# Performance work log

Measured on AMD Instinct MI355X. Metric: run time of the kernel, lower is better.

## Reference

```python
"""Hybrid streaming-encoder layer: parallel gated branches (Griffin-style merge).

Inputs:  x   (BATCH, SEQ, D_MODEL) float32 residual stream
         mem (BATCH, MEM_LEN, D_MODEL) float32 fixed memory tokens
         per-layer parameters stacked on a leading DEPTH axis.
Output:  (BATCH, SEQ, D_MODEL) float32.

Per layer: h = RMSNorm(x); one combined input projection of h feeds three
branches -- forgetting attention (FoX), an S5 complex-diagonal state-space layer
(+GLU) and a 4-head cross-attention into mem. Each branch output is multiplied
by a SiLU gate of its own width, projected to D_MODEL, the three projections
are merged with per-channel sigmoid gates computed from h, followed by one
output projection and a residual add. A final RMSNorm closes the trunk.
"""
import math
import jax, jax.numpy as jnp
from jax import lax
import numpy as np

D_MODEL = 1024
BATCH = 4
SEQ = 8192
DEPTH = 1

MEM_LEN = 256
EPS = 1e-6
NEG = -1e30

FOX_HEAD_DIM = 64
D_FOX = 3 * D_MODEL // 4
FOX_HEADS = D_FOX // FOX_HEAD_DIM
Q_BLOCK = 128

D_S5 = 3 * D_MODEL // 4
S5_GROUP = 16
S5_GROUPS = D_S5 // S5_GROUP
S5_STATE = 64

D_MEM = D_MODEL // 2
MEM_HEADS = 4
MEM_HEAD_DIM = D_MEM // MEM_HEADS

N_BRANCH = 3
IN_SIZES = (D_FOX, D_FOX, D_FOX, FOX_HEADS, D_FOX,
            D_S5, D_S5,
            D_MEM, D_MEM,
            N_BRANCH * D_MODEL)
N_IN = sum(IN_SIZES)


def rms_norm(x, g):
    xf = x.astype(jnp.float32)
    y = xf * lax.rsqrt(jnp.mean(xf * xf, axis=-1, keepdims=True) + EPS)
    return (y * g.astype(jnp.float32)).astype(x.dtype)


def split_cols(z):
    offs = np.cumsum(np.array(IN_SIZES))[:-1].tolist()
    return jnp.split(z, offs, axis=-1)


def forgetting_attention(q, k, v, log_f):
    """q,k,v: (B,L,H,Dh); log_f: (B,L,H) float32 log forget gates.
    logit[t,s] = q_t.k_s/sqrt(Dh) + F_t - F_s for s<=t, F = cumsum(log_f)."""
    Bn, L, H, Dh = q.shape
    nb = L // Q_BLOCK
    F = jnp.cumsum(log_f, axis=1).transpose(0, 2, 1)
    kh = k.astype(jnp.float32).transpose(0, 2, 1, 3)
    vh = v.astype(jnp.float32).transpose(0, 2, 1, 3)
    qb = (q.astype(jnp.float32) * (Dh ** -0.5)).reshape(Bn, nb, Q_BLOCK, H, Dh).transpose(1, 0, 3, 2, 4)
    Fq = F.reshape(Bn, H, nb, Q_BLOCK).transpose(2, 0, 1, 3)
    starts = jnp.arange(nb, dtype=jnp.int32) * Q_BLOCK
    key_pos = jnp.arange(L, dtype=jnp.int32)

    def block(args):
        qi, Fi, s0 = args
        s = jnp.einsum('bhqd,bhkd->bhqk', qi, kh)
        s = s + Fi[..., None] - F[:, :, None, :]
        qpos = s0 + jnp.arange(Q_BLOCK, dtype=jnp.int32)
        s = jnp.where(key_pos[None, :] <= qpos[:, None], s, NEG)
        p = jax.nn.softmax(s, axis=-1)
        return jnp.einsum('bhqk,bhkd->bhqd', p, vh)

    out = lax.map(block, (qb, Fq, starts))
    return out.transpose(1, 0, 3, 2, 4).reshape(Bn, L, H * Dh).astype(q.dtype)


def s5_ssm(u, lam_re, lam_im, log_step, b_re, b_im, c_re, c_im, d_skip):
    """u: (B,L,D_S5). Groups of S5_GROUP channels drive a complex diagonal state
    of size S5_STATE (MIMO). ZOH discretisation; y = Re(C h) + D*u."""
    Bn, L, _ = u.shape
    f32 = jnp.float32
    uf = u.astype(f32).reshape(Bn, L, S5_GROUPS, S5_GROUP)
    step = jnp.exp(log_step.astype(f32))[:, None]
    lr, li = lam_re.astype(f32), lam_im.astype(f32)
    mag = jnp.exp(lr * step)
    ab_re, ab_im = mag * jnp.cos(li * step), mag * jnp.sin(li * step)
    den = lr * lr + li * li
    nr, ni = ab_re - 1.0, ab_im
    f_re = (nr * lr + ni * li) / den
    f_im = (ni * lr - nr * li) / den
    br, bi = b_re.astype(f32), b_im.astype(f32)
    bb_re = f_re[..., None] * br - f_im[..., None] * bi
    bb_im = f_re[..., None] * bi + f_im[..., None] * br
    x_re = jnp.einsum('gph,blgh->blgp', bb_re, uf)
    x_im = jnp.einsum('gph,blgh->blgp', bb_im, uf)
    a_re = jnp.broadcast_to(ab_re[None, None], (1, L, S5_GROUPS, S5_STATE))
    a_im = jnp.broadcast_to(ab_im[None, None], (1, L, S5_GROUPS, S5_STATE))

    def combine(e1, e2):
        a1r, a1i, b1r, b1i = e1
        a2r, a2i, b2r, b2i = e2
        return (a2r * a1r - a2i * a1i,
                a2r * a1i + a2i * a1r,
                a2r * b1r - a2i * b1i + b2r,
                a2r * b1i + a2i * b1r + b2i)

    _, _, h_re, h_im = lax.associative_scan(combine, (a_re, a_im, x_re, x_im), axis=1)
    y = (jnp.einsum('ghp,blgp->blgh', c_re.astype(f32), h_re)
         - jnp.einsum('ghp,blgp->blgh', c_im.astype(f32), h_im))
    y = y + d_skip.astype(f32).reshape(S5_GROUPS, S5_GROUP) * uf
    return y.reshape(Bn, L, D_S5).astype(u.dtype)


def memory_attention(q, mk, mv):
    """q: (B,L,Hm,Dm); mk,mv: (B,M,Hm,Dm)."""
    Bn, L = q.shape[:2]
    s = jnp.einsum('blhd,bmhd->bhlm', q.astype(jnp.float32), mk.astype(jnp.float32)) * (MEM_HEAD_DIM ** -0.5)
    p = jax.nn.softmax(s, axis=-1)
    o = jnp.einsum('bhlm,bmhd->blhd', p, mv.astype(jnp.float32))
    return o.reshape(Bn, L, D_MEM).astype(q.dtype)


def setup_inputs(seed: int = 0) -> dict:
    key = jax.random.key(seed)
    ks = jax.random.split(key, 24)
    f32 = jnp.float32
    nrm = lambda k, shape, scale: jax.random.normal(k, shape, f32) * scale
    x = nrm(ks[0], (BATCH, SEQ, D_MODEL), 1.0)
    mem = nrm(ks[1], (BATCH, MEM_LEN, D_MODEL), 1.0)
    g_norm = 1.0 + nrm(ks[2], (DEPTH, D_MODEL), 0.02)
    g_mem_norm = 1.0 + nrm(ks[3], (DEPTH, D_MODEL), 0.02)
    g_final = 1.0 + nrm(ks[4], (D_MODEL,), 0.02)
    w_in = nrm(ks[5], (DEPTH, D_MODEL, N_IN), D_MODEL ** -0.5)
    b_forget = jax.random.uniform(ks[6], (DEPTH, FOX_HEADS), f32, 1.0, 4.0)
    b_merge = nrm(ks[7], (DEPTH, N_BRANCH * D_MODEL), 0.01)
    w_mem_kv = nrm(ks[8], (DEPTH, D_MODEL, 2 * D_MEM), D_MODEL ** -0.5)
    lam_re = -0.5 + nrm(ks[9], (DEPTH, S5_GROUPS, S5_STATE), 0.01)
    lam_im = (math.pi * jnp.arange(S5_STATE, dtype=f32))[None, None, :] + nrm(ks[10], (DEPTH, S5_GROUPS, S5_STATE), 0.01)
    log_step = jax.random.uniform(ks[11], (DEPTH, S5_GROUPS), f32, math.log(1e-3), math.log(1e-1))
    s5_b_re = nrm(ks[12], (DEPTH, S5_GROUPS, S5_STATE, S5_GROUP), (2 * S5_GROUP) ** -0.5)
    s5_b_im = nrm(ks[13], (DEPTH, S5_GROUPS, S5_STATE, S5_GROUP), (2 * S5_GROUP) ** -0.5)
    s5_c_re = nrm(ks[14], (DEPTH, S5_GROUPS, S5_GROUP, S5_STATE), (2 * S5_STATE) ** -0.5)
    s5_c_im = nrm(ks[15], (DEPTH, S5_GROUPS, S5_GROUP, S5_STATE), (2 * S5_STATE) ** -0.5)
    s5_d = nrm(ks[16], (DEPTH, D_S5), 1.0)
    w_glu = nrm(ks[17], (DEPTH, D_S5, D_S5), D_S5 ** -0.5)
    b_glu = nrm(ks[18], (DEPTH, D_S5), 0.01)
    w_proj_fox = nrm(ks[19], (DEPTH, D_FOX, D_MODEL), D_FOX ** -0.5)
    w_proj_s5 = nrm(ks[20], (DEPTH, D_S5, D_MODEL), D_S5 ** -0.5)
    w_proj_mem = nrm(ks[21], (DEPTH, D_MEM, D_MODEL), D_MEM ** -0.5)
    w_out = nrm(ks[22], (DEPTH, D_MODEL, D_MODEL), D_MODEL ** -0.5)
    return {"x": x, "mem": mem, "g_norm": g_norm, "g_mem_norm": g_mem_norm, "g_final": g_final,
            "w_in": w_in, "b_forget": b_forget, "b_merge": b_merge, "w_mem_kv": w_mem_kv,
            "lam_re": lam_re, "lam_im": lam_im, "log_step": log_step,
            "s5_b_re": s5_b_re, "s5_b_im": s5_b_im, "s5_c_re": s5_c_re, "s5_c_im": s5_c_im,
            "s5_d": s5_d, "w_glu": w_glu, "b_glu": b_glu,
            "w_proj_fox": w_proj_fox, "w_proj_s5": w_proj_s5, "w_proj_mem": w_proj_mem, "w_out": w_out}


def reference(x, mem, g_norm, g_mem_norm, g_final, w_in, b_forget, b_merge, w_mem_kv,
              lam_re, lam_im, log_step, s5_b_re, s5_b_im, s5_c_re, s5_c_im, s5_d,
              w_glu, b_glu, w_proj_fox, w_proj_s5, w_proj_mem, w_out):
    Bn, L, _ = x.shape
    M = mem.shape[1]
    for l in range(DEPTH):
        h = rms_norm(x, g_norm[l])
        z = h @ w_in[l]
        q, k, v, fl, gf, u, gs, qm, gm, gl = split_cols(z)

        log_f = jax.nn.log_sigmoid(fl.astype(jnp.float32) + b_forget[l].astype(jnp.float32))
        y_fox = forgetting_attention(q.reshape(Bn, L, FOX_HEADS, FOX_HEAD_DIM),
                                     k.reshape(Bn, L, FOX_HEADS, FOX_HEAD_DIM),
                                     v.reshape(Bn, L, FOX_HEADS, FOX_HEAD_DIM), log_f)
        y_fox = y_fox * jax.nn.silu(gf)

        y_s5 = s5_ssm(u, lam_re[l], lam_im[l], log_step[l], s5_b_re[l], s5_b_im[l],
                      s5_c_re[l], s5_c_im[l], s5_d[l])
        y_s5 = jax.nn.gelu(y_s5)
        y_s5 = y_s5 * jax.nn.sigmoid(y_s5 @ w_glu[l] + b_glu[l])
        y_s5 = y_s5 * jax.nn.silu(gs)

        kv = rms_norm(mem, g_mem_norm[l]) @ w_mem_kv[l]
        mk, mv = jnp.split(kv, 2, axis=-1)
        y_mem = memory_attention(qm.reshape(Bn, L, MEM_HEADS, MEM_HEAD_DIM),
                                 mk.reshape(Bn, M, MEM_HEADS, MEM_HEAD_DIM),
                                 mv.reshape(Bn, M, MEM_HEADS, MEM_HEAD_DIM))
        y_mem = y_mem * jax.nn.silu(gm)

        gates = jax.nn.sigmoid(gl + b_merge[l]).reshape(Bn, L, N_BRANCH, D_MODEL)
        merged = (gates[:, :, 0] * (y_fox @ w_proj_fox[l])
                  + gates[:, :, 1] * (y_s5 @ w_proj_s5[l])
                  + gates[:, :, 2] * (y_mem @ w_proj_mem[l]))
        x = x + merged @ w_out[l]
    return rms_norm(x, g_final)
```

## Files before the change

### kernel.hip

```cpp
#include <hip/hip_runtime.h>
#include <hip/hip_cooperative_groups.h>
#include <stdint.h>
#include <stdio.h>
namespace cg = cooperative_groups;

#ifndef COOP
#define COOP 1
#define XCD_MODE 0
#endif

#define DI __device__ __forceinline__
#ifdef ONLY_PHASE
#define PH(n) ((n) == ONLY_PHASE && p.phase_lo <= (n) && (n) <= p.phase_hi)
#else
#define PH(n) (p.phase_lo <= (n) && (n) <= p.phase_hi)
#endif
#define SYNC_BEFORE(n)                                        \
  if (p.phase_lo < (n) && (n) <= p.phase_hi) {                \
    xcd_barrier(xb);                                          \
  }
typedef unsigned short u16;
using bf16x8 = __attribute__((ext_vector_type(8))) short;
using f32x4 = __attribute__((ext_vector_type(4))) float;
using u32x4 = __attribute__((ext_vector_type(4))) unsigned;
using u32x2 = __attribute__((ext_vector_type(2))) unsigned;

constexpr int T_ = 32768, L_ = 8192;
constexpr int LDS_BYTES = 73728;
constexpr int NPHASE = 9;

constexpr size_t MiB = 1u << 20;
constexpr int KLD = 1088;
constexpr size_t OFF_H = 0;
constexpr size_t OFF_Q = 68 * MiB;
constexpr size_t OFF_GF = 116 * MiB;
constexpr size_t OFF_U = 164 * MiB;
constexpr size_t OFF_GS = 212 * MiB;
constexpr size_t OFF_YS5A = 260 * MiB;
constexpr size_t OFF_QM = 308 * MiB;
constexpr size_t OFF_GM = 340 * MiB;
constexpr size_t OFF_MERGED = 372 * MiB;
constexpr size_t OFF_WINT = 440 * MiB;
constexpr size_t OFF_WGLT = 453 * MiB;
constexpr size_t OFF_WKVT = 460 * MiB;
constexpr size_t OFF_WOUTT = 463 * MiB;
constexpr size_t OFF_WPFT = 466 * MiB;
constexpr size_t OFF_WPST = 468 * MiB;
constexpr size_t OFF_WPMT = 470 * MiB;
constexpr size_t OFF_WGLUT = 471 * MiB;
constexpr size_t OFF_MEMN = 473 * MiB;
constexpr size_t OFF_MK = 476 * MiB;
constexpr size_t OFF_MVT = 477 * MiB;
constexpr size_t OFF_LOGF = 478 * MiB;
constexpr size_t OFF_F = 480 * MiB;
constexpr size_t OFF_S5AB = 482 * MiB;
constexpr size_t OFF_S5BB = 483 * MiB;
constexpr size_t OFF_S5S = 484 * MiB;
constexpr size_t OFF_PART = 496 * MiB;
constexpr size_t OFF_GATE = OFF_GS;
constexpr size_t OFF_CTL = 498 * MiB;
constexpr size_t WS_END = 499 * MiB;

struct Params {
  const float *x, *mem, *g_norm, *g_mem_norm, *g_final, *w_in, *b_forget, *b_merge, *w_mem_kv;
  const float *lam_re, *lam_im, *log_step, *b_re, *b_im, *c_re, *c_im, *s5_d, *w_glu, *b_glu;
  const float *w_pf, *w_ps, *w_pm, *w_out;
  float* out;
  char* ws;
  int phase_lo, phase_hi;
};

DI u16 f2bf(float x) { unsigned u = __float_as_uint(x); u += 0x7fffu + ((u >> 16) & 1u); return (u16)(u >> 16); }
DI unsigned pack2(float a, float b) { return (unsigned)f2bf(a) | ((unsigned)f2bf(b) << 16); }
DI float bflo(unsigned v) { return __uint_as_float(v << 16); }
DI float bfhi(unsigned v) { return __uint_as_float(v & 0xffff0000u); }
DI float sigmoidf_(float x) { return 1.f / (1.f + __expf(-x)); }
DI float siluf_(float x) { return x / (1.f + __expf(-x)); }
DI float gelu_tanh(float x) {
  float z = 0.7978845608028654f * (x + 0.044715f * x * x * x);
  float e = __expf(2.f * z);
  float th = 1.f - 2.f / (e + 1.f);
  return 0.5f * x * (1.f + th);
}
DI float wave_sum(float v) {
#pragma unroll
  for (int o = 32; o > 0; o >>= 1) v += __shfl_xor(v, o);
  return v;
}
DI f32x4 mfma16(bf16x8 a, bf16x8 b, f32x4 c) { return __builtin_amdgcn_mfma_f32_16x16x32_bf16(a, b, c, 0, 0, 0); }

template <bool SWAP, int DEPTH = 1>
DI void gemm_core(f32x4 (&acc)[4][4], const u16* __restrict__ A, int lda, const u16* __restrict__ Bt, int ldb, int K, char* smem) {
  const int tid = threadIdx.x, lane = tid & 63, w = tid >> 6, wr = w >> 1, wc = w & 1, l15 = lane & 15, g = lane >> 4;
  const int lrow = tid >> 3, lch = tid & 7;
  const char* ap = (const char*)A;
  const char* bp = (const char*)Bt;
  const unsigned aoff = (unsigned)(lrow * lda + lch * 8) * 2u;
  const unsigned boff = (unsigned)(lrow * ldb + lch * 8) * 2u;
  u32x4 ra0[4], rb0[4], ra1[4], rb1[4];
  const int nk = K >> 6;
#define G_LOAD(RA, RB, KT)                                                        \
  _Pragma("unroll") for (int c = 0; c < 4; ++c) {                                 \
    RA[c] = *(const u32x4*)(ap + ((size_t)c * 64 * lda + (KT) * 128) + aoff);     \
    RB[c] = *(const u32x4*)(bp + ((size_t)c * 64 * ldb + (KT) * 128) + boff);     \
  }
#define G_STORE(RA, RB, BO)                                                       \
  _Pragma("unroll") for (int c = 0; c < 4; ++c) {                                 \
    *(u32x4*)(wbase + (BO) + c * 32 * 128) = RA[c];                               \
    *(u32x4*)(wbase + (BO) + 16384 + c * 32 * 128) = RB[c];                       \
  }
#define G_COMPUTE(BO)                                                             \
  {                                                                               \
    bf16x8 af[2][4], bfr[2][4];                                                   \
    _Pragma("unroll") for (int i = 0; i < 4; ++i) af[0][i] = *(const bf16x8*)(ard0 + (BO) + i * 16 * 128);  \
    _Pragma("unroll") for (int j = 0; j < 4; ++j) bfr[0][j] = *(const bf16x8*)(brd0 + (BO) + j * 16 * 128); \
    _Pragma("unroll") for (int i = 0; i < 4; ++i) af[1][i] = *(const bf16x8*)(ard1 + (BO) + i * 16 * 128);  \
    _Pragma("unroll") for (int j = 0; j < 4; ++j) bfr[1][j] = *(const bf16x8*)(brd1 + (BO) + j * 16 * 128); \
    __builtin_amdgcn_sched_barrier(0);                                            \
    __builtin_amdgcn_s_setprio(1);                                                \
    _Pragma("unroll") for (int s = 0; s < 2; ++s)                                 \
      _Pragma("unroll") for (int i = 0; i < 4; ++i)                               \
        _Pragma("unroll") for (int j = 0; j < 4; ++j)                             \
          acc[i][j] = SWAP ? mfma16(bfr[s][j], af[s][i], acc[i][j]) : mfma16(af[s][i], bfr[s][j], acc[i][j]); \
    __builtin_amdgcn_s_setprio(0);                                                \
  }
  char* wbase = smem + lrow * 128 + ((lch ^ ((lrow >> 1) & 7)) << 4);
  const int hsw = l15 >> 1;
  const char* ard0 = smem + (wr * 64 + l15) * 128 + ((g ^ hsw) << 4);
  const char* ard1 = smem + (wr * 64 + l15) * 128 + (((4 + g) ^ hsw) << 4);
  const char* brd0 = smem + 16384 + (wc * 64 + l15) * 128 + ((g ^ hsw) << 4);
  const char* brd1 = smem + 16384 + (wc * 64 + l15) * 128 + (((4 + g) ^ hsw) << 4);
  if constexpr (DEPTH == 2) {
    G_LOAD(ra0, rb0, 0);
    G_LOAD(ra1, rb1, 1);
    G_STORE(ra0, rb0, 0);
    __syncthreads();
    for (int kt = 0; kt < nk; kt += 2) {
      if (kt + 2 < nk) G_LOAD(ra0, rb0, kt + 2);
      __builtin_amdgcn_sched_barrier(0);
      G_COMPUTE(0);
      __builtin_amdgcn_sched_barrier(0);
      G_STORE(ra1, rb1, 32768);
      __syncthreads();
      if (kt + 3 < nk) G_LOAD(ra1, rb1, kt + 3);
      __builtin_amdgcn_sched_barrier(0);
      G_COMPUTE(32768);
      __builtin_amdgcn_sched_barrier(0);
      if (kt + 2 < nk) G_STORE(ra0, rb0, 0);
      __syncthreads();
    }
  } else {
    G_LOAD(ra0, rb0, 0);
    G_STORE(ra0, rb0, 0);
    __syncthreads();
    for (int kt = 0; kt < nk; kt += 2) {
      G_LOAD(ra0, rb0, kt + 1);
      __builtin_amdgcn_sched_barrier(0);
      G_COMPUTE(0);
      __builtin_amdgcn_sched_barrier(0);
      G_STORE(ra0, rb0, 32768);
      __syncthreads();
      if (kt + 2 < nk) G_LOAD(ra0, rb0, kt + 2);
      __builtin_amdgcn_sched_barrier(0);
      G_COMPUTE(32768);
      __builtin_amdgcn_sched_barrier(0);
      if (kt + 2 < nk) G_STORE(ra0, rb0, 0);
      __syncthreads();
    }
  }
#undef G_LOAD
#undef G_STORE
#undef G_COMPUTE
}

DI void zero_acc(f32x4 (&acc)[4][4]) {
#pragma unroll
  for (int i = 0; i < 4; ++i)
#pragma unroll
    for (int j = 0; j < 4; ++j) acc[i][j] = f32x4{0.f, 0.f, 0.f, 0.f};
}

DI void swz(int v, int NT, int GN, int& mt, int& nt) {
#if XCD_MODE == 0
  int xcd = v & 7, j = v >> 3;
#else
  int xcd = (v & 511) >> 6, j = ((v >> 9) << 6) + (v & 63);
#endif
  int per_mg = 8 * NT;
  int mg = j / per_mg, r = j - mg * per_mg;
  int ng = r / (8 * GN), wv = r - ng * (8 * GN);
  mt = xcd * 32 + mg * 8 + (wv & 7);
  nt = ng * GN + (wv >> 3);
}

DI void epi_rowmajor(const f32x4 (&acc)[4][4], u16* dst, int ld, int m0, int c0, int mode) {
  const int tid = threadIdx.x, lane = tid & 63, w = tid >> 6, wr = w >> 1, wc = w & 1, l15 = lane & 15, g = lane >> 4;
#pragma unroll
  for (int i = 0; i < 4; ++i) {
    const size_t row = (size_t)(m0 + wr * 64 + i * 16 + l15);
#pragma unroll
    for (int j = 0; j < 4; ++j) {
      f32x4 v = acc[i][j];
      if (mode == 1) { v[0] *= 0.125f; v[1] *= 0.125f; v[2] *= 0.125f; v[3] *= 0.125f; }
      else if (mode == 2) { v[0] = siluf_(v[0]); v[1] = siluf_(v[1]); v[2] = siluf_(v[2]); v[3] = siluf_(v[3]); }
      u32x2 o = {pack2(v[0], v[1]), pack2(v[2], v[3])};
      *(u32x2*)(dst + row * ld + c0 + wc * 64 + j * 16 + g * 4) = o;
    }
  }
}
DI void epi_transposed(const f32x4 (&acc)[4][4], u16* dst, int m0, int c0, int H, int lgDh, int lgLk) {
  const int tid = threadIdx.x, lane = tid & 63, w = tid >> 6, wr = w >> 1, wc = w & 1, l15 = lane & 15, g = lane >> 4;
#pragma unroll
  for (int i = 0; i < 4; ++i) {
    const int token = m0 + wr * 64 + i * 16 + g * 4;
    const int bidx = token >> lgLk, tl = token & ((1 << lgLk) - 1);
#pragma unroll
    for (int j = 0; j < 4; ++j) {
      const int col = c0 + wc * 64 + j * 16 + l15;
      const int head = col >> lgDh, d = col & ((1 << lgDh) - 1);
      f32x4 v = acc[i][j];
      u32x2 o = {pack2(v[0], v[1]), pack2(v[2], v[3])};
      *(u32x2*)(dst + ((((((size_t)bidx * H + head) << lgDh) + d) << lgLk) + tl)) = o;
    }
  }
}

// ... 93 lines not shown
      for (int kt = 0; kt < 4; ++kt)
#pragma unroll
        for (int qi = 0; qi < NQ; ++qi) st[kt][qi] = f32x4{0, 0, 0, 0};
#pragma unroll
      for (int s = 0; s < D / 32; ++s) {
        bf16x8 kf[4];
#pragma unroll
        for (int kt = 0; kt < 4; ++kt) kf[kt] = *(const bf16x8*)(Ks + (kt * 16 + l15) * KROW + s * 64 + g * 16);
#pragma unroll
        for (int kt = 0; kt < 4; ++kt)
#pragma unroll
          for (int qi = 0; qi < NQ; ++qi) st[kt][qi] = mfma16(kf[kt], qf[qi][s], st[kt][qi]);
      }
      if (FOX) {
        const bool need_mask = (s0 + 63 > qlo);
#pragma unroll
        for (int kt = 0; kt < 4; ++kt) {
          f32x4 fk = *(const f32x4*)(Fs + (kt * 16 + g * 4) * 4);
#pragma unroll
          for (int qi = 0; qi < NQ; ++qi) {
            const int qpos = qlo + qi * 16 + l15;
#pragma unroll
            for (int r = 0; r < 4; ++r) {
              float v = st[kt][qi][r] + fq[qi] - fk[r];
              if (need_mask && (s0 + kt * 16 + g * 4 + r > qpos)) v = -1e30f;
              st[kt][qi][r] = v;
            }
          }
        }
      } else {
#pragma unroll
        for (int kt = 0; kt < 4; ++kt)
#pragma unroll
          for (int qi = 0; qi < NQ; ++qi)
#pragma unroll
            for (int r = 0; r < 4; ++r) st[kt][qi][r] *= scale;
      }
      float alpha[NQ];
#pragma unroll
      for (int qi = 0; qi < NQ; ++qi) {
        float mx = st[0][qi][0];
#pragma unroll
        for (int kt = 0; kt < 4; ++kt)
#pragma unroll
          for (int r = 0; r < 4; ++r) mx = fmaxf(mx, st[kt][qi][r]);
        mx = fmaxf(mx, __shfl_xor(mx, 16));
        mx = fmaxf(mx, __shfl_xor(mx, 32));
        const float mnew = fmaxf(mrun[qi], mx);
        alpha[qi] = __expf(mrun[qi] - mnew);
        mrun[qi] = mnew;
        float ps = 0.f;
#pragma unroll
        for (int kt = 0; kt < 4; ++kt)
#pragma unroll
          for (int r = 0; r < 4; ++r) {
            float p = __expf(st[kt][qi][r] - mnew);
            st[kt][qi][r] = p;
            ps += p;
          }
        lsum[qi] = lsum[qi] * alpha[qi] + ps;
      }
      bf16x8 pb[2][NQ];
#pragma unroll
      for (int kp = 0; kp < 2; ++kp)
#pragma unroll
        for (int qi = 0; qi < NQ; ++qi) {
          u32x4 t = {pack2(st[2 * kp][qi][0], st[2 * kp][qi][1]), pack2(st[2 * kp][qi][2], st[2 * kp][qi][3]),
                     pack2(st[2 * kp + 1][qi][0], st[2 * kp + 1][qi][1]), pack2(st[2 * kp + 1][qi][2], st[2 * kp + 1][qi][3])};
          pb[kp][qi] = __builtin_bit_cast(bf16x8, t);
        }
#pragma unroll
      for (int dt = 0; dt < D / 16; ++dt) {
#pragma unroll
        for (int r = 0; r < 4; ++r)
#pragma unroll
          for (int qi = 0; qi < NQ; ++qi) ot[dt][qi][r] *= alpha[qi];
#pragma unroll
        for (int kp = 0; kp < 2; ++kp) {
          u32x2 lo = *(const u32x2*)(Vs + (dt * 16 + l15) * 144 + (kp * 32 + g * 4) * 2);
          u32x2 hi = *(const u32x2*)(Vs + (dt * 16 + l15) * 144 + (kp * 32 + 16 + g * 4) * 2);
          u32x4 t = {lo[0], lo[1], hi[0], hi[1]};
          bf16x8 vf = __builtin_bit_cast(bf16x8, t);
#pragma unroll
          for (int qi = 0; qi < NQ; ++qi) ot[dt][qi] = mfma16(vf, pb[kp][qi], ot[dt][qi]);
        }
      }
      if (FOX) {
        const float f0 = *(const float*)Fs;
        ok = true;
#pragma unroll
        for (int qi = 0; qi < NQ; ++qi) ok = ok && (qk[qi] + fq[qi] - f0 - mrun[qi] <= -30.f);
      }
    }
    __builtin_amdgcn_sched_barrier(0);
    if (PF && j > 0) ATT_STORE(cur ^ BUF);
    if (FOX) {
      const bool wave_ok = (__ballot(ok) == ~0ull);
      if (lane == 0) flags[(itn & 1) * 4 + w] = wave_ok ? 1 : 0;
      __syncthreads();
      const int* fl = flags + (itn & 1) * 4;
      if (fl[0] & fl[1] & fl[2] & fl[3]) break;
    } else {
      __syncthreads();
    }
  }
#undef ATT_LOAD
#undef ATT_STORE
#undef krow
#undef kch
#undef vrow
#undef vch
#pragma unroll
  for (int qi = 0; qi < NQ; ++qi) {
    float l = lsum[qi];
// ... 296 lines not shown
        const float* src = logf + (size_t)seq * L_ + tid * 32;
        float* dst = Fbuf + (size_t)seq * L_ + tid * 32;
        float v[32];
#pragma unroll
        for (int i = 0; i < 8; ++i) {
          float4 t = *(const float4*)(src + i * 4);
          v[4 * i] = t.x; v[4 * i + 1] = t.y; v[4 * i + 2] = t.z; v[4 * i + 3] = t.w;
        }
        float run = 0.f;
#pragma unroll
        for (int i = 0; i < 32; ++i) { run += v[i]; v[i] = run; }
        float incl = run;
#pragma unroll
        for (int o = 1; o < 64; o <<= 1) {
          float t = __shfl_up(incl, o);
          if (lane >= o) incl += t;
        }
        if (lane == 63) sm[w] = incl;
        __syncthreads();
        float base = incl - run;
        for (int w2 = 0; w2 < w; ++w2) base += sm[w2];
#pragma unroll
        for (int i = 0; i < 8; ++i) {
          float4 t = make_float4(v[4 * i] + base, v[4 * i + 1] + base, v[4 * i + 2] + base, v[4 * i + 3] + base);
          *(float4*)(dst + i * 4) = t;
        }
        __syncthreads();
      }
      for (int v = bid; v < 11264 + 64; v += nblk) {
        const u16 *A, *Bt;
        int m0, n0;
        bool kvtile = v >= 11264;
        if (!kvtile) {
          int mt, nt;
          swz(v, 44, 4, mt, nt);
          m0 = mt * 128; n0 = nt * 128;
          A = hbuf + (size_t)m0 * KLD; Bt = WinT + (size_t)n0 * KLD;
        } else {
          int kv = v - 11264;
          m0 = (kv >> 3) * 128; n0 = (kv & 7) * 128;
          A = memn + (size_t)m0 * KLD; Bt = WkvT + (size_t)n0 * KLD;
        }
        const bool transp = kvtile ? (n0 >= 512) : (n0 >= 1536 && n0 < 2304);
        f32x4 acc[4][4];
        zero_acc(acc);
        if (transp) {
          gemm_core<false, 1>(acc, A, KLD, Bt, KLD, 1024, smem);
          if (kvtile) epi_transposed(acc, mvT, m0, n0 - 512, 4, 7, 8);
          else epi_transposed(acc, vT, m0, n0 - 1536, 12, 6, 13);
        } else {
          gemm_core<true>(acc, A, KLD, Bt, KLD, 1024, smem);
          u16* dst; int ld, c0, mode;
          if (kvtile) { dst = mkbuf; ld = 512; c0 = n0; mode = 0; }
          else if (n0 < 768) { dst = qbuf; ld = 768; c0 = n0; mode = 1; }
          else if (n0 < 1536) { dst = kbuf; ld = 768; c0 = n0 - 768; mode = 0; }
          else if (n0 < 3072) { dst = gfbuf; ld = 768; c0 = n0 - 2304; mode = 2; }
          else if (n0 < 3840) { dst = ubuf; ld = 768; c0 = n0 - 3072; mode = 0; }
          else if (n0 < 4608) { dst = gsbuf; ld = 768; c0 = n0 - 3840; mode = 2; }
          else if (n0 < 5120) { dst = qmbuf; ld = 512; c0 = n0 - 4608; mode = 0; }
          else { dst = gmbuf; ld = 512; c0 = n0 - 5120; mode = 2; }
          epi_rowmajor(acc, dst, ld, m0, c0, mode);
          if (!kvtile && n0 >= 768 && n0 < 1536) {
            float mxv = 0.f;
#pragma unroll
            for (int i = 0; i < 4; ++i) {
              float ss = 0.f;
#pragma unroll
              for (int j = 0; j < 4; ++j)
#pragma unroll
                for (int r = 0; r < 4; ++r) {
                  const float v = __uint_as_float(((unsigned)f2bf(acc[i][j][r])) << 16);
                  ss += v * v;
                }
              ss += __shfl_xor(ss, 16);
              ss += __shfl_xor(ss, 32);
              mxv = fmaxf(mxv, ss);
            }
#pragma unroll
            for (int o = 1; o < 16; o <<= 1) mxv = fmaxf(mxv, __shfl_xor(mxv, o));
            if (lane == 0) atomicMax(&ctl[(m0 >> 13) * 12 + ((n0 - 768) >> 6) + (w & 1)], __float_as_uint(mxv));
          }
        }
      }
    }
// ... 14 lines not shown
        if (it >= 3072) break;
        {
#ifndef NO_FOX
          const int qt = 63 - it / 48, bh = it % 48, b = bh / 12, h = bh % 12;
          const int q0 = qt * 128;
          const size_t qoff = ((size_t)(b * L_ + q0)) * 768 + h * 64;
          attn_item<64, true, true, 2>(qbuf + qoff, 768, kbuf + (size_t)b * L_ * 768 + h * 64, 768,
                              vT + (size_t)(b * 12 + h) * 64 * L_, L_, Fbuf + (size_t)(b * 12 + h) * L_, q0, 2 * qt + 2,
                              gfbuf + qoff, qbuf + qoff, 1.f, sqrtf(__uint_as_float(ctl[b * 12 + h])), smem);
#endif
        }
      }
      for (;;) {
        NEXT_ITEM(65);
        if (it >= 2048) break;
        {
#ifndef NO_MEM
          const int im = it;
          const int hm = im & 3, qt = (im >> 2) & 127, b = im >> 9;
          const int q0 = qt * 64;
          const size_t qoff = ((size_t)(b * L_ + q0)) * 512 + hm * 128;
          attn_item<128, false, false, 1>(qmbuf + qoff, 512, mkbuf + (size_t)b * 256 * 512 + hm * 128, 512,
                                mvT + (size_t)(b * 4 + hm) * 128 * 256, 256, nullptr, q0, 4,
                                gmbuf + qoff, qmbuf + qoff, 0.08838834764831845f, 0.f, smem);
#endif
        }
      }
      for (;;) {
        NEXT_ITEM(66);
        if (it >= 1536) break;
        {
#ifndef NO_S5P1
          const int wi = it * 4 + w;
          const int g = wi % 48, cg = (wi / 48) & 31, b = wi / (48 * 32);
          char* xs = smem + w * 12800;
          const int gp = g * 64 + lane;
          bf16x8 ah[8], al[8];
          s5_load_bfrag(bbar, g, l15, g4, ah, al);
          const float2 ab = abar[gp];
#pragma unroll 1
          for (int ci = 0; ci < 4; ++ci) {
          const int c = cg * 4 + ci;
          const u16* ub0 = ubuf + ((size_t)(b * L_ + c * 64 + l15)) * 768 + g * 16;
          u32x4 uq[4];
#pragma unroll
          for (int sub = 0; sub < 4; ++sub) {
            uq[sub] = u32x4{0u, 0u, 0u, 0u};
// ... 47 lines not shown
            hr = nhr; hi = nhi;
          }
        }
      }
    }
    SYNC_BEFORE(4);
    if (PH(4)) {
      TIDVARS
      for (int it = bid; it < 1536; it += nblk) {
        const int wi = it * 4 + w;
        const int g = wi % 48, cg = (wi / 48) & 31, b = wi / (48 * 32);
        char* xs = smem + w * 12800;
        char* stt = xs + 8448;
        const int gp = g * 64 + lane;
        bf16x8 ah[8], al[8];
        s5_load_bfrag(bbar, g, l15, g4, ah, al);
        const float2 ab = abar[gp];
        bf16x8 cf[4];
#pragma unroll
        for (int s = 0; s < 4; ++s) {
          const float* cs = (s < 2 ? p.c_re : p.c_im) + (size_t)(g * 16 + l15) * 64 + (s & 1) * 32 + g4 * 8;
          float4 t0 = *(const float4*)cs, t1 = *(const float4*)(cs + 4);
          const float sg = (s < 2) ? 1.f : -1.f;
          u32x4 t = {pack2(sg * t0.x, sg * t0.y), pack2(sg * t0.z, sg * t0.w), pack2(sg * t1.x, sg * t1.y), pack2(sg * t1.z, sg * t1.w)};
          cf[s] = __builtin_bit_cast(bf16x8, t);
        }
        const float4 dsk = *(const float4*)(p.s5_d + g * 16 + g4 * 4);
#pragma unroll 1
        for (int ci = 0; ci < 4; ++ci) {
        const int c = cg * 4 + ci;
        const u16* ub0 = ubuf + ((size_t)(b * L_ + c * 64 + l15)) * 768 + g * 16;
        const float2 hc = Sst[((size_t)(b * 128 + c) * 48 + g) * 64 + lane];
        float hr = hc.x, hi = hc.y;
        u32x4 uq[4];
        u32x2 uvq[4];
#pragma unroll
        for (int sub = 0; sub < 4; ++sub) {
          uq[sub] = u32x4{0u, 0u, 0u, 0u};
          if (g4 < 2) uq[sub] = *(const u32x4*)(ub0 + (size_t)sub * 16 * 768 + g4 * 8);
          uvq[sub] = *(const u32x2*)(ub0 + (size_t)sub * 16 * 768 + g4 * 4);
        }
        asm volatile("s_waitcnt lgkmcnt(0)" ::: "memory");
#pragma unroll
        for (int sub = 0; sub < 4; ++sub) {
          s5_xsub(uq[sub], ah, al, xs, l15, g4);
          asm volatile("s_waitcnt lgkmcnt(0)" ::: "memory");
#pragma unroll
// ... 46 lines not shown
            const int n = n0 + wc * 64 + j * 16 + g4 * 4;
            const float4 bg = *(const float4*)(p.b_glu + n);
            const u32x2 av = *(const u32x2*)(ys5a + row * 768 + n);
            const u32x2 sv = *(const u32x2*)(gsbuf + row * 768 + n);
            float o0 = bflo(av[0]) * sigmoidf_(acc[i][j][0] + bg.x) * bflo(sv[0]);
            float o1 = bfhi(av[0]) * sigmoidf_(acc[i][j][1] + bg.y) * bfhi(sv[0]);
            float o2 = bflo(av[1]) * sigmoidf_(acc[i][j][2] + bg.z) * bflo(sv[1]);
            float o3 = bfhi(av[1]) * sigmoidf_(acc[i][j][3] + bg.w) * bfhi(sv[1]);
            u32x2 o = {pack2(o0, o1), pack2(o2, o3)};
            *(u32x2*)(ubuf + row * 768 + n) = o;
          }
        }
      }
    }
    SYNC_BEFORE(6);
    if (PH(6)) {
      TIDVARS
      for (int v = bid; v < 256 * 8; v += nblk) {
        int mt, nt;
        swz(v, 8, 4, mt, nt);
        const int m0 = mt * 128, n0 = nt * 128;
        const int wr = w >> 1, wc = w & 1;
        char* gstash = ws + OFF_GATE + (size_t)bid * 32768;
        char* mstash = ws + OFF_GF + (size_t)bid * 65536;
        const unsigned toff = (unsigned)tid * 16u;
#pragma unroll 1
        for (int stp = 0; stp < 6; ++stp) {
          const int br = stp >> 1;
          const u16* Ab; const u16* Wb; int Kb; int ldk;
          if (!(stp & 1)) { Ab = hbuf + (size_t)m0 * KLD; Wb = WglT + (size_t)(br * 1024 + n0) * KLD; Kb = 1024; }
          else if (br == 0) { Ab = qbuf + (size_t)m0 * 768; Wb = WpfT + (size_t)n0 * 768; Kb = 768; }
          else if (br == 1) { Ab = ubuf + (size_t)m0 * 768; Wb = WpsT + (size_t)n0 * 768; Kb = 768; }
          else { Ab = qmbuf + (size_t)m0 * 512; Wb = WpmT + (size_t)n0 * 512; Kb = 512; }
          f32x4 acc[4][4];
          zero_acc(acc);
          ldk = (Kb == 1024) ? KLD : Kb;
          gemm_core<true, 1>(acc, Ab, ldk, Wb, ldk, Kb, smem);
          if (!(stp & 1)) {
#pragma unroll
            for (int j = 0; j < 4; ++j) {
              const float4 bm = *(const float4*)(p.b_merge + br * 1024 + n0 + wc * 64 + j * 16 + g4 * 4);
#pragma unroll
              for (int i = 0; i < 4; i += 2) {
                u32x4 gq = {pack2(sigmoidf_(acc[i][j][0] + bm.x), sigmoidf_(acc[i][j][1] + bm.y)),
                            pack2(sigmoidf_(acc[i][j][2] + bm.z), sigmoidf_(acc[i][j][3] + bm.w)),
                            pack2(sigmoidf_(acc[i + 1][j][0] + bm.x), sigmoidf_(acc[i + 1][j][1] + bm.y)),
                            pack2(sigmoidf_(acc[i + 1][j][2] + bm.z), sigmoidf_(acc[i + 1][j][3] + bm.w))};
                *(u32x4*)(gstash + (j * 2 + (i >> 1)) * 4096 + toff) = gq;
              }
            }
          } else {
#pragma unroll
            for (int j = 0; j < 4; ++j)
#pragma unroll
              for (int i = 0; i < 4; i += 2) {
                const u32x4 gq = *(const u32x4*)(gstash + (j * 2 + (i >> 1)) * 4096 + toff);
                acc[i][j][0] *= bflo(gq[0]); acc[i][j][1] *= bfhi(gq[0]);
                acc[i][j][2] *= bflo(gq[1]); acc[i][j][3] *= bfhi(gq[1]);
                acc[i + 1][j][0] *= bflo(gq[2]); acc[i + 1][j][1] *= bfhi(gq[2]);
                acc[i + 1][j][2] *= bflo(gq[3]); acc[i + 1][j][3] *= bfhi(gq[3]);
              }
            if (br > 0) {
#pragma unroll
              for (int i = 0; i < 4; ++i)
#pragma unroll
                for (int j = 0; j < 4; ++j) {
                  const f32x4 pv = *(const f32x4*)(mstash + (i * 4 + j) * 4096 + toff);
                  acc[i][j] += pv;
                }
            }
            if (br < 2) {
#pragma unroll
              for (int i = 0; i < 4; ++i)
#pragma unroll
                for (int j = 0; j < 4; ++j) *(f32x4*)(mstash + (i * 4 + j) * 4096 + toff) = acc[i][j];
            } else {
              epi_rowmajor(acc, merged, KLD, m0, n0, 0);
            }
          }
        }
      }
    }
    SYNC_BEFORE(7);
    if (PH(7)) {
      TIDVARS
      for (int v = bid; v < 256 * 8; v += nblk) {
        int mt, nt;
        swz(v, 8, 4, mt, nt);
        const int m0 = mt * 128, n0 = nt * 128;
        const int wr = w >> 1, wc = w & 1;
        f32x4 acc[4][4];
        zero_acc(acc);
        gemm_core<true>(acc, merged + (size_t)m0 * KLD, KLD, WoutT + (size_t)n0 * KLD, KLD, 1024, smem);
#pragma unroll
        for (int i = 0; i < 4; ++i) {
          const size_t row = (size_t)(m0 + wr * 64 + i * 16 + l15);
          float ss = 0.f;
#pragma unroll
          for (int j = 0; j < 4; ++j) {
            const int n = n0 + wc * 64 + j * 16 + g4 * 4;
            const float4 xv = *(const float4*)(p.x + row * 1024 + n);
            float4 o = make_float4(xv.x + acc[i][j][0], xv.y + acc[i][j][1], xv.z + acc[i][j][2], xv.w + acc[i][j][3]);
            ss += o.x * o.x + o.y * o.y + o.z * o.z + o.w * o.w;
            *(float4*)(p.out + row * 1024 + n) = o;
          }
          ss += __shfl_xor(ss, 16);
          ss += __shfl_xor(ss, 32);
          if (g4 == 0) part[row * 16 + nt * 2 + wc] = ss;
        }
      }
    }
    SYNC_BEFORE(8);
    if (PH(8)) {
      TIDVARS
      for (int row = bid * 4 + w; row < T_; row += nblk * 4) {
        float ss = (lane < 16) ? part[(size_t)row * 16 + lane] : 0.f;
        ss = wave_sum(ss);
        const float rstd = rsqrtf(ss * (1.f / 1024.f) + 1e-6f);
        float* o = p.out + (size_t)row * 1024;
#pragma unroll
        for (int i = 0; i < 4; ++i) {
          float4 v = *(const float4*)(o + i * 256 + lane * 4);
          const float4 gv = *(const float4*)(p.g_final + i * 256 + lane * 4);
          v.x *= rstd * gv.x; v.y *= rstd * gv.y; v.z *= rstd * gv.z; v.w *= rstd * gv.w;
          *(float4*)(o + i * 256 + lane * 4) = v;
        }
      }
    }
  }
}

extern "C" void kernel_launch(void* const* d_in, const int* in_sizes, int n_in, void* d_out, int out_size, void* d_ws,
                              size_t ws_size, hipStream_t stream) {
  static int grid_blocks = 0;
  if (!grid_blocks) {
    if (ws_size < WS_END || n_in != 23) {
      fprintf(stderr, "kernel_launch: unexpected ws_size %zu (need %zu) or n_in %d\n", ws_size, (size_t)WS_END, n_in);
      grid_blocks = -1;
      return;
    }
    int dev = 0, cus = 0, per_cu = 0;
    (void)hipGetDevice(&dev);
    (void)hipDeviceGetAttribute(&cus, hipDeviceAttributeMultiprocessorCount, dev);
    (void)hipFuncSetAttribute((const void*)mega, hipFuncAttributeMaxDynamicSharedMemorySize, LDS_BYTES);
    (void)hipOccupancyMaxActiveBlocksPerMultiprocessor(&per_cu, (const void*)mega, 256, LDS_BYTES);
    per_cu = (per_cu >= 2) ? 2 : 1;
    grid_blocks = cus * per_cu;
  }
// ... 30 lines not shown
```

Baseline: 2.085 ms.

## Use hardware bf16 packing, exp2 softmax, lazy rescale, register merge accumulation

Replaces software bf16 rounding with v_cvt_pk_bf16_f32 and moves the attention softmax to the exp2 domain by folding log2e into the Q scale and the forget-gate cumsum. Online-softmax rescaling is skipped unless some row max grows, and the fq term is dropped from the logits because it is a per-query constant. The merge GEMM now keeps branch partial sums in registers instead of spilling to a workspace stash, and uses a leaner gemm variant that needs fewer registers. Other changes stage the in-projection epilogue through LDS for coalesced stores and process two rows per wave in the final RMSNorm. Together these cut VALU work and memory traffic, but they change rounding behaviour and raise register pressure in the merge phase.

```diff
diff --git a/kernel.hip b/kernel.hip
--- a/kernel.hip
+++ b/kernel.hip
@@ -30,6 +30,8 @@
 constexpr int NPHASE = 9;
 
 constexpr size_t MiB = 1u << 20;
+constexpr float LOG2E = 1.4426950408889634f;
+constexpr float QSCALE = 0.125f * LOG2E;
 constexpr int KLD = 1088;
 constexpr size_t OFF_H = 0;
 constexpr size_t OFF_Q = 68 * MiB;
@@ -70,8 +72,19 @@
   int phase_lo, phase_hi;
 };
 
-DI u16 f2bf(float x) { unsigned u = __float_as_uint(x); u += 0x7fffu + ((u >> 16) & 1u); return (u16)(u >> 16); }
-DI unsigned pack2(float a, float b) { return (unsigned)f2bf(a) | ((unsigned)f2bf(b) << 16); }
+DI unsigned pack2(float a, float b) {
+  unsigned r;
+  asm volatile("v_cvt_pk_bf16_f32 %0, %1, %2" : "=v"(r) : "v"(a), "v"(b));
+  return r;
+}
+DI u32x4 pack8_mfma(float a0, float a1, float a2, float a3, float a4, float a5, float a6, float a7) {
+  u32x4 r;
+  asm volatile("v_cvt_pk_bf16_f32 %0, %4, %5\n\tv_cvt_pk_bf16_f32 %1, %6, %7\n\tv_cvt_pk_bf16_f32 %2, %8, %9\n\tv_cvt_pk_bf16_f32 %3, %10, %11\n\ts_nop 1"
+               : "=&v"(r[0]), "=&v"(r[1]), "=&v"(r[2]), "=&v"(r[3])
+               : "v"(a0), "v"(a1), "v"(a2), "v"(a3), "v"(a4), "v"(a5), "v"(a6), "v"(a7));
+  return r;
+}
+DI u16 f2bf(float x) { return (u16)(pack2(x, x) & 0xffffu); }
 DI float bflo(unsigned v) { return __uint_as_float(v << 16); }
 DI float bfhi(unsigned v) { return __uint_as_float(v & 0xffff0000u); }
 DI float sigmoidf_(float x) { return 1.f / (1.f + __expf(-x)); }
@@ -89,7 +102,7 @@
 }
 DI f32x4 mfma16(bf16x8 a, bf16x8 b, f32x4 c) { return __builtin_amdgcn_mfma_f32_16x16x32_bf16(a, b, c, 0, 0, 0); }
 
-template <bool SWAP, int DEPTH = 1>
+template <bool SWAP, int DEPTH = 1, bool LEAN = false>
 DI void gemm_core(f32x4 (&acc)[4][4], const u16* __restrict__ A, int lda, const u16* __restrict__ Bt, int ldb, int K, char* smem) {
   const int tid = threadIdx.x, lane = tid & 63, w = tid >> 6, wr = w >> 1, wc = w & 1, l15 = lane & 15, g = lane >> 4;
   const int lrow = tid >> 3, lch = tid & 7;
@@ -109,7 +122,7 @@
     *(u32x4*)(wbase + (BO) + c * 32 * 128) = RA[c];                               \
     *(u32x4*)(wbase + (BO) + 16384 + c * 32 * 128) = RB[c];                       \
   }
-#define G_COMPUTE(BO)                                                             \
+#define G_COMPUTE_FULL(BO)                                                             \
   {                                                                               \
     bf16x8 af[2][4], bfr[2][4];                                                   \
     _Pragma("unroll") for (int i = 0; i < 4; ++i) af[0][i] = *(const bf16x8*)(ard0 + (BO) + i * 16 * 128);  \
@@ -124,6 +137,17 @@
           acc[i][j] = SWAP ? mfma16(bfr[s][j], af[s][i], acc[i][j]) : mfma16(af[s][i], bfr[s][j], acc[i][j]); \
     __builtin_amdgcn_s_setprio(0);                                                \
   }
+#define G_COMPUTE_LEAN(BO)                                                        \
+  _Pragma("unroll") for (int s = 0; s < 2; ++s) {                                 \
+    bf16x8 af[4];                                                                 \
+    _Pragma("unroll") for (int i = 0; i < 4; ++i) af[i] = *(const bf16x8*)((s ? ard1 : ard0) + (BO) + i * 16 * 128);  \
+    _Pragma("unroll") for (int j = 0; j < 4; ++j) {                               \
+      const bf16x8 bfr = *(const bf16x8*)((s ? brd1 : brd0) + (BO) + j * 16 * 128);   \
+      _Pragma("unroll") for (int i = 0; i < 4; ++i)                               \
+        acc[i][j] = SWAP ? mfma16(bfr, af[i], acc[i][j]) : mfma16(af[i], bfr, acc[i][j]); \
+    }                                                                             \
+  }
+#define G_COMPUTE(BO) if constexpr (LEAN) { G_COMPUTE_LEAN(BO) } else { G_COMPUTE_FULL(BO) }
   char* wbase = smem + lrow * 128 + ((lch ^ ((lrow >> 1) & 7)) << 4);
   const int hsw = l15 >> 1;
   const char* ard0 = smem + (wr * 64 + l15) * 128 + ((g ^ hsw) << 4);
@@ -149,6 +173,49 @@
       if (kt + 2 < nk) G_STORE(ra0, rb0, 0);
       __syncthreads();
     }
+  } else if constexpr (LEAN) {
+#define G_LOADH(P, OFF, LD, KT)                                                   \
+  _Pragma("unroll") for (int c = 0; c < 4; ++c) ra0[c] = *(const u32x4*)((P) + ((size_t)c * 64 * (LD) + (KT) * 128) + (OFF));
+#define G_STOREH(BO)                                                              \
+  _Pragma("unroll") for (int c = 0; c < 4; ++c) *(u32x4*)(wbase + (BO) + c * 32 * 128) = ra0[c];
+#define G_COMPUTE_S(BO, S)                                                        \
+  {                                                                               \
+    bf16x8 af[4];                                                                 \
+    _Pragma("unroll") for (int i = 0; i < 4; ++i) af[i] = *(const bf16x8*)((S ? ard1 : ard0) + (BO) + i * 16 * 128);  \
+    _Pragma("unroll") for (int j = 0; j < 4; ++j) {                               \
+      const bf16x8 bfr = *(const bf16x8*)((S ? brd1 : brd0) + (BO) + j * 16 * 128);   \
+      _Pragma("unroll") for (int i = 0; i < 4; ++i)                               \
+        acc[i][j] = SWAP ? mfma16(bfr, af[i], acc[i][j]) : mfma16(af[i], bfr, acc[i][j]); \
+    }                                                                             \
+  }
+#define G_HALF(CUR, NXT, KTN)                                                     \
+  {                                                                               \
+    const int ktn_ = (KTN) < nk ? (KTN) : nk - 1;                                 \
+    G_LOADH(ap, aoff, lda, ktn_)                                                  \
+    __builtin_amdgcn_sched_barrier(0);                                            \
+    G_COMPUTE_S(CUR, 0)                                                           \
+    __builtin_amdgcn_sched_barrier(0);                                            \
+    G_STOREH(NXT)                                                                 \
+    G_LOADH(bp, boff, ldb, ktn_)                                                  \
+    __builtin_amdgcn_sched_barrier(0);                                            \
+    G_COMPUTE_S(CUR, 1)                                                           \
+    __builtin_amdgcn_sched_barrier(0);                                            \
+    G_STOREH((NXT) + 16384)                                                       \
+    __syncthreads();                                                              \
+  }
+    G_LOADH(ap, aoff, lda, 0)
+    G_STOREH(0)
+    G_LOADH(bp, boff, ldb, 0)
+    G_STOREH(16384)
+    __syncthreads();
+    for (int kt = 0; kt < nk; kt += 2) {
+      G_HALF(0, 32768, kt + 1)
+      G_HALF(32768, 0, kt + 2)
+    }
+#undef G_LOADH
+#undef G_STOREH
+#undef G_COMPUTE_S
+#undef G_HALF
   } else {
     G_LOAD(ra0, rb0, 0);
     G_STORE(ra0, rb0, 0);
@@ -171,6 +238,8 @@
 #undef G_LOAD
 #undef G_STORE
 #undef G_COMPUTE
+#undef G_COMPUTE_FULL
+#undef G_COMPUTE_LEAN
 }
 
 DI void zero_acc(f32x4 (&acc)[4][4]) {
@@ -193,7 +262,30 @@
   nt = ng * GN + (wv >> 3);
 }
 
-DI void epi_rowmajor(const f32x4 (&acc)[4][4], u16* dst, int ld, int m0, int c0, int mode) {
+DI void epi_rowmajor(const f32x4 (&acc)[4][4], u16* dst, int ld, int m0, int c0, int mode, char* smem) {
+  const int tid = threadIdx.x, lane = tid & 63, w = tid >> 6, wr = w >> 1, wc = w & 1, l15 = lane & 15, g = lane >> 4;
+#pragma unroll
+  for (int i = 0; i < 4; ++i) {
+    const int row = wr * 64 + i * 16 + l15;
+#pragma unroll
+    for (int j = 0; j < 4; ++j) {
+      f32x4 v = acc[i][j];
+      if (mode == 1) { v[0] *= QSCALE; v[1] *= QSCALE; v[2] *= QSCALE; v[3] *= QSCALE; }
+      else if (mode == 2) { v[0] = siluf_(v[0]); v[1] = siluf_(v[1]); v[2] = siluf_(v[2]); v[3] = siluf_(v[3]); }
+      u32x2 o = {pack2(v[0], v[1]), pack2(v[2], v[3])};
+      *(u32x2*)(smem + row * 272 + (wc * 64 + j * 16 + g * 4) * 2) = o;
+    }
+  }
+  __syncthreads();
+#pragma unroll
+  for (int c = 0; c < 8; ++c) {
+    const int id = c * 256 + tid, row = id >> 4, ch = id & 15;
+    const u32x4 v = *(const u32x4*)(smem + row * 272 + ch * 16);
+    *(u32x4*)(dst + (size_t)(m0 + row) * ld + c0 + ch * 8) = v;
+  }
+  __syncthreads();
+}
+DI void epi_rowmajor_direct(const f32x4 (&acc)[4][4], u16* dst, int ld, int m0, int c0, int mode) {
   const int tid = threadIdx.x, lane = tid & 63, w = tid >> 6, wr = w >> 1, wc = w & 1, l15 = lane & 15, g = lane >> 4;
 #pragma unroll
   for (int i = 0; i < 4; ++i) {
@@ -201,7 +293,7 @@
 #pragma unroll
     for (int j = 0; j < 4; ++j) {
       f32x4 v = acc[i][j];
-      if (mode == 1) { v[0] *= 0.125f; v[1] *= 0.125f; v[2] *= 0.125f; v[3] *= 0.125f; }
+      if (mode == 1) { v[0] *= QSCALE; v[1] *= QSCALE; v[2] *= QSCALE; v[3] *= QSCALE; }
       else if (mode == 2) { v[0] = siluf_(v[0]); v[1] = siluf_(v[1]); v[2] = siluf_(v[2]); v[3] = siluf_(v[3]); }
       u32x2 o = {pack2(v[0], v[1]), pack2(v[2], v[3])};
       *(u32x2*)(dst + row * ld + c0 + wc * 64 + j * 16 + g * 4) = o;
@@ -341,7 +433,7 @@
             const int qpos = qlo + qi * 16 + l15;
 #pragma unroll
             for (int r = 0; r < 4; ++r) {
-              float v = st[kt][qi][r] + fq[qi] - fk[r];
+              float v = st[kt][qi][r] - fk[r];
               if (need_mask && (s0 + kt * 16 + g * 4 + r > qpos)) v = -1e30f;
               st[kt][qi][r] = v;
             }
@@ -355,7 +447,8 @@
 #pragma unroll
             for (int r = 0; r < 4; ++r) st[kt][qi][r] *= scale;
       }
-      float alpha[NQ];
+      float mxl[NQ];
+      bool upd = false;
 #pragma unroll
       for (int qi = 0; qi < NQ; ++qi) {
         float mx = st[0][qi][0];
@@ -363,37 +456,51 @@
         for (int kt = 0; kt < 4; ++kt)
 #pragma unroll
           for (int r = 0; r < 4; ++r) mx = fmaxf(mx, st[kt][qi][r]);
-        mx = fmaxf(mx, __shfl_xor(mx, 16));
-        mx = fmaxf(mx, __shfl_xor(mx, 32));
-        const float mnew = fmaxf(mrun[qi], mx);
-        alpha[qi] = __expf(mrun[qi] - mnew);
-        mrun[qi] = mnew;
+        mxl[qi] = mx;
+        upd = upd || (mx > mrun[qi]);
+      }
+      const bool resc = __any(upd);
+      if (resc) {
+#pragma unroll
+        for (int qi = 0; qi < NQ; ++qi) {
+          float mx = mxl[qi];
+          mx = fmaxf(mx, __shfl_xor(mx, 16));
+          mx = fmaxf(mx, __shfl_xor(mx, 32));
+          const float mnew = fmaxf(mrun[qi], mx);
+          const float al = __builtin_amdgcn_exp2f(mrun[qi] - mnew);
+          mrun[qi] = mnew;
+          lsum[qi] *= al;
+#pragma unroll
+          for (int dt = 0; dt < D / 16; ++dt)
+#pragma unroll
+            for (int r = 0; r < 4; ++r) ot[dt][qi][r] *= al;
+        }
+      }
+#pragma unroll
+      for (int qi = 0; qi < NQ; ++qi) {
+        const float mref = mrun[qi];
         float ps = 0.f;
 #pragma unroll
         for (int kt = 0; kt < 4; ++kt)
 #pragma unroll
           for (int r = 0; r < 4; ++r) {
-            float p = __expf(st[kt][qi][r] - mnew);
+            float p = __builtin_amdgcn_exp2f(st[kt][qi][r] - mref);
             st[kt][qi][r] = p;
             ps += p;
           }
-        lsum[qi] = lsum[qi] * alpha[qi] + ps;
+        lsum[qi] += ps;
       }
       bf16x8 pb[2][NQ];
 #pragma unroll
       for (int kp = 0; kp < 2; ++kp)
 #pragma unroll
         for (int qi = 0; qi < NQ; ++qi) {
-          u32x4 t = {pack2(st[2 * kp][qi][0], st[2 * kp][qi][1]), pack2(st[2 * kp][qi][2], st[2 * kp][qi][3]),
-                     pack2(st[2 * kp + 1][qi][0], st[2 * kp + 1][qi][1]), pack2(st[2 * kp + 1][qi][2], st[2 * kp + 1][qi][3])};
+          u32x4 t = pack8_mfma(st[2 * kp][qi][0], st[2 * kp][qi][1], st[2 * kp][qi][2], st[2 * kp][qi][3],
+                               st[2 * kp + 1][qi][0], st[2 * kp + 1][qi][1], st[2 * kp + 1][qi][2], st[2 * kp + 1][qi][3]);
           pb[kp][qi] = __builtin_bit_cast(bf16x8, t);
         }
 #pragma unroll
       for (int dt = 0; dt < D / 16; ++dt) {
-#pragma unroll
-        for (int r = 0; r < 4; ++r)
-#pragma unroll
-          for (int qi = 0; qi < NQ; ++qi) ot[dt][qi][r] *= alpha[qi];
 #pragma unroll
         for (int kp = 0; kp < 2; ++kp) {
           u32x2 lo = *(const u32x2*)(Vs + (dt * 16 + l15) * 144 + (kp * 32 + g * 4) * 2);
@@ -408,7 +515,7 @@
         const float f0 = *(const float*)Fs;
         ok = true;
 #pragma unroll
-        for (int qi = 0; qi < NQ; ++qi) ok = ok && (qk[qi] + fq[qi] - f0 - mrun[qi] <= -30.f);
+        for (int qi = 0; qi < NQ; ++qi) ok = ok && (qk[qi] - f0 - mrun[qi] <= -30.f * LOG2E);
       }
     }
     __builtin_amdgcn_sched_barrier(0);
@@ -751,7 +858,7 @@
         for (int w2 = 0; w2 < w; ++w2) base += sm[w2];
 #pragma unroll
         for (int i = 0; i < 8; ++i) {
-          float4 t = make_float4(v[4 * i] + base, v[4 * i + 1] + base, v[4 * i + 2] + base, v[4 * i + 3] + base);
+          float4 t = make_float4((v[4 * i] + base) * LOG2E, (v[4 * i + 1] + base) * LOG2E, (v[4 * i + 2] + base) * LOG2E, (v[4 * i + 3] + base) * LOG2E);
           *(float4*)(dst + i * 4) = t;
         }
         __syncthreads();
@@ -788,7 +895,7 @@
           else if (n0 < 4608) { dst = gsbuf; ld = 768; c0 = n0 - 3840; mode = 2; }
           else if (n0 < 5120) { dst = qmbuf; ld = 512; c0 = n0 - 4608; mode = 0; }
           else { dst = gmbuf; ld = 512; c0 = n0 - 5120; mode = 2; }
-          epi_rowmajor(acc, dst, ld, m0, c0, mode);
+          epi_rowmajor(acc, dst, ld, m0, c0, mode, smem);
           if (!kvtile && n0 >= 768 && n0 < 1536) {
             float mxv = 0.f;
 #pragma unroll
@@ -849,7 +956,7 @@
           const size_t qoff = ((size_t)(b * L_ + q0)) * 512 + hm * 128;
           attn_item<128, false, false, 1>(qmbuf + qoff, 512, mkbuf + (size_t)b * 256 * 512 + hm * 128, 512,
                                 mvT + (size_t)(b * 4 + hm) * 128 * 256, 256, nullptr, q0, 4,
-                                gmbuf + qoff, qmbuf + qoff, 0.08838834764831845f, 0.f, smem);
+                                gmbuf + qoff, qmbuf + qoff, 0.08838834764831845f * LOG2E, 0.f, smem);
 #endif
         }
       }
@@ -943,7 +1050,7 @@
           const float* cs = (s < 2 ? p.c_re : p.c_im) + (size_t)(g * 16 + l15) * 64 + (s & 1) * 32 + g4 * 8;
           float4 t0 = *(const float4*)cs, t1 = *(const float4*)(cs + 4);
           const float sg = (s < 2) ? 1.f : -1.f;
-          u32x4 t = {pack2(sg * t0.x, sg * t0.y), pack2(sg * t0.z, sg * t0.w), pack2(sg * t1.x, sg * t1.y), pack2(sg * t1.z, sg * t1.w)};
+          u32x4 t = pack8_mfma(sg * t0.x, sg * t0.y, sg * t0.z, sg * t0.w, sg * t1.x, sg * t1.y, sg * t1.z, sg * t1.w);
           cf[s] = __builtin_bit_cast(bf16x8, t);
         }
         const float4 dsk = *(const float4*)(p.s5_d + g * 16 + g4 * 4);
@@ -1036,7 +1143,8 @@
         const int m0 = mt * 128, n0 = nt * 128;
         const int wr = w >> 1, wc = w & 1;
         char* gstash = ws + OFF_GATE + (size_t)bid * 32768;
-        char* mstash = ws + OFF_GF + (size_t)bid * 65536;
+        f32x4 accm[4][4];
+        zero_acc(accm);
         const unsigned toff = (unsigned)tid * 16u;
 #pragma unroll 1
         for (int stp = 0; stp < 6; ++stp) {
@@ -1049,7 +1157,7 @@
           f32x4 acc[4][4];
           zero_acc(acc);
           ldk = (Kb == 1024) ? KLD : Kb;
-          gemm_core<true, 1>(acc, Ab, ldk, Wb, ldk, Kb, smem);
+          gemm_core<true, 1, true>(acc, Ab, ldk, Wb, ldk, Kb, smem);
           if (!(stp & 1)) {
 #pragma unroll
             for (int j = 0; j < 4; ++j) {
@@ -1073,24 +1181,11 @@
                 acc[i][j][2] *= bflo(gq[1]); acc[i][j][3] *= bfhi(gq[1]);
                 acc[i + 1][j][0] *= bflo(gq[2]); acc[i + 1][j][1] *= bfhi(gq[2]);
                 acc[i + 1][j][2] *= bflo(gq[3]); acc[i + 1][j][3] *= bfhi(gq[3]);
+                accm[i][j] += acc[i][j];
+                accm[i + 1][j] += acc[i + 1][j];
+                __builtin_amdgcn_sched_barrier(0);
               }
-            if (br > 0) {
-#pragma unroll
-              for (int i = 0; i < 4; ++i)
-#pragma unroll
-                for (int j = 0; j < 4; ++j) {
-                  const f32x4 pv = *(const f32x4*)(mstash + (i * 4 + j) * 4096 + toff);
-                  acc[i][j] += pv;
-                }
-            }
-            if (br < 2) {
-#pragma unroll
-              for (int i = 0; i < 4; ++i)
-#pragma unroll
-                for (int j = 0; j < 4; ++j) *(f32x4*)(mstash + (i * 4 + j) * 4096 + toff) = acc[i][j];
-            } else {
-              epi_rowmajor(acc, merged, KLD, m0, n0, 0);
-            }
+            if (br == 2) epi_rowmajor_direct(accm, merged, KLD, m0, n0, 0);
           }
         }
       }
@@ -1127,17 +1222,32 @@
     SYNC_BEFORE(8);
     if (PH(8)) {
       TIDVARS
-      for (int row = bid * 4 + w; row < T_; row += nblk * 4) {
-        float ss = (lane < 16) ? part[(size_t)row * 16 + lane] : 0.f;
-        ss = wave_sum(ss);
-        const float rstd = rsqrtf(ss * (1.f / 1024.f) + 1e-6f);
-        float* o = p.out + (size_t)row * 1024;
+      for (int row = bid * 4 + w; row < T_; row += nblk * 8) {
+        const int row2 = row + nblk * 4;
+        const bool has2 = row2 < T_;
+        float ssa = (lane < 16) ? part[(size_t)row * 16 + lane] : 0.f;
+        float ssb = (has2 && lane < 16) ? part[(size_t)row2 * 16 + lane] : 0.f;
+        float* oa = p.out + (size_t)row * 1024;
+        float* ob = p.out + (size_t)(has2 ? row2 : row) * 1024;
+        float4 va[4], vb[4];
 #pragma unroll
         for (int i = 0; i < 4; ++i) {
-          float4 v = *(const float4*)(o + i * 256 + lane * 4);
+          va[i] = *(const float4*)(oa + i * 256 + lane * 4);
+          vb[i] = *(const float4*)(ob + i * 256 + lane * 4);
+        }
+        ssa = wave_sum(ssa);
+        ssb = wave_sum(ssb);
+        const float ra = rsqrtf(ssa * (1.f / 1024.f) + 1e-6f);
+        const float rb = rsqrtf(ssb * (1.f / 1024.f) + 1e-6f);
+#pragma unroll
+        for (int i = 0; i < 4; ++i) {
           const float4 gv = *(const float4*)(p.g_final + i * 256 + lane * 4);
-          v.x *= rstd * gv.x; v.y *= rstd * gv.y; v.z *= rstd * gv.z; v.w *= rstd * gv.w;
-          *(float4*)(o + i * 256 + lane * 4) = v;
+          va[i].x *= ra * gv.x; va[i].y *= ra * gv.y; va[i].z *= ra * gv.z; va[i].w *= ra * gv.w;
+          *(float4*)(oa + i * 256 + lane * 4) = va[i];
+          if (has2) {
+            vb[i].x *= rb * gv.x; vb[i].y *= rb * gv.y; vb[i].z *= rb * gv.z; vb[i].w *= rb * gv.w;
+            *(float4*)(ob + i * 256 + lane * 4) = vb[i];
+          }
         }
       }
     }
```

Measured after the change: 1.978 ms (median of 2 runs). 1.05x faster.
